# Optimization experiments

Measured on AMD Instinct MI355X. Metric: run time of the kernel, lower is better.

Reference implementation:

```python
"""One inference step of a 1-layer hybrid decoder trunk (Hymba-style parallel head groups).

Each layer: RMSNorm -> ONE combined input projection whose columns are partitioned between
  (A) a Mamba-2 SSD head group (32 heads x 64, 4 B/C groups, state 128, width-4 causal conv on x/B/C,
      per-token-exact chunked scan, D skip, SiLU z-gate + gated RMSNorm), and
  (B) a short gated convolution group (LFM2 style: y = B * conv3(C * h), times a SiLU gate path, RMSNorm),
concatenated -> ONE output projection -> residual add. Final RMSNorm. 16 learned meta tokens are
prepended to prompt sequences (their own leading partial chunk) and dropped from y_prompt.

Inputs:
  x_prompt (BATCH, SEQ, D_MODEL), x_sample (DEC_BATCH, DEC_SEQ, D_MODEL)
  state_ssm        (DEPTH, DEC_BATCH, SSD_HEADS, SSD_HEADDIM, SSD_STATE)  SSD recurrent state
  state_ssd_conv   (DEPTH, DEC_BATCH, SSD_CONV-1, D_XBC)  last 3 pre-conv x/B/C rows
  state_short_conv (DEPTH, DEC_BATCH, SC_CONV-1, D_SC)    last 2 pre-conv (C*h) rows
  weights (stacked over DEPTH).
Output tuple:
  (y_prompt (BATCH, SEQ, D_MODEL), y_sample (DEC_BATCH, DEC_SEQ, D_MODEL),
   ssm_prompt (DEPTH, BATCH, H, P, N), ssd_conv_prompt (DEPTH, BATCH, 3, D_XBC), short_conv_prompt (DEPTH, BATCH, 2, D_SC),
   ssm_sample (DEPTH, DEC_BATCH, H, P, N), ssd_conv_sample (DEPTH, DEC_BATCH, 3, D_XBC), short_conv_sample (DEPTH, DEC_BATCH, 2, D_SC))
"""
import math, functools
import jax, jax.numpy as jnp
from jax import lax

D_MODEL = 2048
BATCH = 4
SEQ = 2048
DEPTH = 1
DEC_BATCH = 128
DEC_SEQ = 1

N_META = 16
D_SSD = D_MODEL
SSD_HEADDIM = 64
SSD_HEADS = D_SSD // SSD_HEADDIM
SSD_GROUPS = 4
SSD_STATE = 128
SSD_CONV = 4
D_SC = D_MODEL
SC_CONV = 3
CHUNK = 128
EPS = 1e-5
D_GN = SSD_GROUPS * SSD_STATE
D_XBC = D_SSD + 2 * D_GN
D_MIX = D_SSD + D_SC
SPLITS = (D_SSD, D_SSD + D_XBC, D_SSD + D_XBC + SSD_HEADS,
          D_SSD + D_XBC + SSD_HEADS + D_SC, D_SSD + D_XBC + SSD_HEADS + 2 * D_SC,
          D_SSD + D_XBC + SSD_HEADS + 3 * D_SC)
D_IN_PROJ = D_SSD + D_XBC + SSD_HEADS + 4 * D_SC


def rmsnorm(x, g):
    xf = x.astype(jnp.float32)
    y = xf * lax.rsqrt(jnp.mean(xf * xf, axis=-1, keepdims=True) + EPS)
    return (y * g.astype(jnp.float32)).astype(x.dtype)


def causal_dwconv(x_full, w):
    k = w.shape[0]
    t = x_full.shape[1] - k + 1
    out = x_full[:, 0:t] * w[0]
    for i in range(1, k):
        out = out + x_full[:, i:i + t] * w[i]
    return out


def ssd_chunked(x, dt, a, bm, cm):
    b, L = x.shape[0], x.shape[1]
    nc = L // CHUNK
    r = SSD_HEADS // SSD_GROUPS
    xf = x.astype(jnp.float32).reshape(b, nc, CHUNK, SSD_GROUPS, r, SSD_HEADDIM)
    dtf = dt.reshape(b, nc, CHUNK, SSD_GROUPS, r)
    bf = bm.astype(jnp.float32).reshape(b, nc, CHUNK, SSD_GROUPS, SSD_STATE)
    cf = cm.astype(jnp.float32).reshape(b, nc, CHUNK, SSD_GROUPS, SSD_STATE)
    a_cs = jnp.cumsum(dtf * a.reshape(SSD_GROUPS, r), axis=2)
    xdt = xf * dtf[..., None]
    seg = a_cs[:, :, :, None] - a_cs[:, :, None]
    causal = jnp.tril(jnp.ones((CHUNK, CHUNK), dtype=bool))[:, :, None, None]
    decay = jnp.exp(jnp.where(causal, seg, -jnp.inf))
    cb = jnp.einsum('bclgn,bcsgn->bclsg', cf, bf)
    m = cb[..., None] * decay
    y_diag = jnp.einsum('bclsgr,bcsgrp->bclgrp', m, xdt)
    decay_end = jnp.exp(a_cs[:, :, -1:] - a_cs)
    states = jnp.einsum('bclgn,bclgr,bclgrp->bcgrpn', bf, decay_end, xdt)
    chunk_decay = jnp.exp(a_cs[:, :, -1])

    def step(s, inp):
        st, dc = inp
        return s * dc[..., None, None] + st, s

    s0 = jnp.zeros((b, SSD_GROUPS, r, SSD_HEADDIM, SSD_STATE), jnp.float32)
    s_fin, s_prev = lax.scan(step, s0, (jnp.moveaxis(states, 1, 0), jnp.moveaxis(chunk_decay, 1, 0)))
    s_prev = jnp.moveaxis(s_prev, 0, 1)
    y_off = jnp.einsum('bclgn,bcgrpn,bclgr->bclgrp', cf, s_prev, jnp.exp(a_cs))
    y = (y_diag + y_off).reshape(b, L, SSD_HEADS, SSD_HEADDIM)
    return y, s_fin.reshape(b, SSD_HEADS, SSD_HEADDIM, SSD_STATE)


def ssd_recurrent(x, dt, a, bm, cm, s0):
    b = x.shape[0]
    r = SSD_HEADS // SSD_GROUPS
    ar = a.reshape(SSD_GROUPS, r)

    def step(s, inp):
        xt, dtt, bt, ct = inp
        xt = xt.astype(jnp.float32).reshape(b, SSD_GROUPS, r, SSD_HEADDIM)
        dtt = dtt.reshape(b, SSD_GROUPS, r)
        s = s * jnp.exp(dtt * ar)[..., None, None] + jnp.einsum('bgrp,bgn->bgrpn', xt * dtt[..., None], bt.astype(jnp.float32))
        yt = jnp.einsum('bgrpn,bgn->bgrp', s, ct.astype(jnp.float32))
        return s, yt.reshape(b, SSD_HEADS, SSD_HEADDIM)

    s_init = s0.astype(jnp.float32).reshape(b, SSD_GROUPS, r, SSD_HEADDIM, SSD_STATE)
    xs_t = (jnp.moveaxis(x, 1, 0), jnp.moveaxis(dt, 1, 0), jnp.moveaxis(bm, 1, 0), jnp.moveaxis(cm, 1, 0))
    s_fin, ys = lax.scan(step, s_init, xs_t)
    return jnp.moveaxis(ys, 0, 1), s_fin.reshape(b, SSD_HEADS, SSD_HEADDIM, SSD_STATE)


def _mixer_layer(u, ssd_buf, sc_buf, ssm_state, norm_w, w_in, conv_ssd_w, conv_ssd_b, dt_bias, a_log,
                 d_skip, ssd_norm_w, conv_sc_w, sc_norm_w, w_out):
    b, t = u.shape[0], u.shape[1]
    hn = rmsnorm(u, norm_w)
    z_ssd, xbc, dt_raw, z_sc, b_sc, c_sc, h_sc = jnp.split(hn @ w_in, SPLITS, axis=-1)
    xbc_full = jnp.concatenate([ssd_buf.astype(xbc.dtype), xbc], axis=1)
    xbc_c = jax.nn.silu(causal_dwconv(xbc_full, conv_ssd_w) + conv_ssd_b)
    new_ssd_buf = xbc_full[:, -(SSD_CONV - 1):]
    xs = xbc_c[..., :D_SSD].reshape(b, t, SSD_HEADS, SSD_HEADDIM)
    bm = xbc_c[..., D_SSD:D_SSD + D_GN].reshape(b, t, SSD_GROUPS, SSD_STATE)
    cm = xbc_c[..., D_SSD + D_GN:].reshape(b, t, SSD_GROUPS, SSD_STATE)
    dt = jax.nn.softplus(dt_raw.astype(jnp.float32) + dt_bias.astype(jnp.float32))
    a = -jnp.exp(a_log.astype(jnp.float32))
    if ssm_state is None:
        pad = CHUNK - N_META
        padf = lambda v: jnp.pad(v, [(0, 0), (pad, 0)] + [(0, 0)] * (v.ndim - 2))
        y, new_state = ssd_chunked(padf(xs), padf(dt), a, padf(bm), padf(cm))
        y = y[:, pad:]
    else:
        y, new_state = ssd_recurrent(xs, dt, a, bm, cm, ssm_state)
    y = y + d_skip.astype(jnp.float32)[:, None] * xs.astype(jnp.float32)
    y = y.reshape(b, t, D_SSD) * jax.nn.silu(z_ssd.astype(jnp.float32))
    y_ssd = rmsnorm(y, ssd_norm_w).astype(u.dtype)
    v = c_sc * h_sc
    v_full = jnp.concatenate([sc_buf.astype(v.dtype), v], axis=1)
    new_sc_buf = v_full[:, -(SC_CONV - 1):]
    y_sc = b_sc * causal_dwconv(v_full, conv_sc_w)
    y_sc = rmsnorm(y_sc * jax.nn.silu(z_sc), sc_norm_w)
    out = jnp.concatenate([y_ssd, y_sc], axis=-1) @ w_out
    return u + out, new_state, new_ssd_buf, new_sc_buf


def setup_inputs(seed: int = 0) -> dict:
    key = jax.random.key(seed)
    ks = jax.random.split(key, 20)
    f32 = jnp.float32
    x_prompt = jax.random.normal(ks[0], (BATCH, SEQ, D_MODEL), f32)
    x_sample = jax.random.normal(ks[1], (DEC_BATCH, DEC_SEQ, D_MODEL), f32)
    state_ssm = 0.1 * jax.random.normal(ks[2], (DEPTH, DEC_BATCH, SSD_HEADS, SSD_HEADDIM, SSD_STATE), f32)
    state_ssd_conv = jax.random.normal(ks[3], (DEPTH, DEC_BATCH, SSD_CONV - 1, D_XBC), f32)
    state_short_conv = jax.random.normal(ks[4], (DEPTH, DEC_BATCH, SC_CONV - 1, D_SC), f32)
    meta_tokens = jax.random.normal(ks[5], (N_META, D_MODEL), f32)
    norm_w = 1.0 + 0.02 * jax.random.normal(ks[6], (DEPTH, D_MODEL), f32)
    w_in = jax.random.normal(ks[7], (DEPTH, D_MODEL, D_IN_PROJ), f32) * D_MODEL ** -0.5
    conv_ssd_w = jax.random.normal(ks[8], (DEPTH, SSD_CONV, D_XBC), f32) * SSD_CONV ** -0.5
    conv_ssd_b = 0.02 * jax.random.normal(ks[9], (DEPTH, D_XBC), f32)
    dt0 = jnp.exp(jax.random.uniform(ks[10], (DEPTH, SSD_HEADS), f32) * (math.log(0.1) - math.log(0.001)) + math.log(0.001))
    dt_bias = dt0 + jnp.log(-jnp.expm1(-dt0))
    a_log = jnp.log(jax.random.uniform(ks[11], (DEPTH, SSD_HEADS), f32, 1.0, 16.0))
    d_skip = 1.0 + 0.1 * jax.random.normal(ks[12], (DEPTH, SSD_HEADS), f32)
    ssd_norm_w = 1.0 + 0.02 * jax.random.normal(ks[13], (DEPTH, D_SSD), f32)
    conv_sc_w = jax.random.normal(ks[14], (DEPTH, SC_CONV, D_SC), f32) * SC_CONV ** -0.5
    sc_norm_w = 1.0 + 0.02 * jax.random.normal(ks[15], (DEPTH, D_SC), f32)
    w_out = jax.random.normal(ks[16], (DEPTH, D_MIX, D_MODEL), f32) * D_MIX ** -0.5
    final_norm_w = 1.0 + 0.02 * jax.random.normal(ks[17], (D_MODEL,), f32)
    return {"x_prompt": x_prompt, "x_sample": x_sample, "state_ssm": state_ssm,
            "state_ssd_conv": state_ssd_conv, "state_short_conv": state_short_conv,
            "meta_tokens": meta_tokens, "norm_w": norm_w, "w_in": w_in, "conv_ssd_w": conv_ssd_w,
            "conv_ssd_b": conv_ssd_b, "dt_bias": dt_bias, "a_log": a_log, "d_skip": d_skip,
            "ssd_norm_w": ssd_norm_w, "conv_sc_w": conv_sc_w, "sc_norm_w": sc_norm_w,
            "w_out": w_out, "final_norm_w": final_norm_w}


def reference(x_prompt, x_sample, state_ssm, state_ssd_conv, state_short_conv, meta_tokens, norm_w, w_in,
              conv_ssd_w, conv_ssd_b, dt_bias, a_log, d_skip, ssd_norm_w, conv_sc_w, sc_norm_w, w_out,
              final_norm_w):
    b_p = x_prompt.shape[0]
    meta = jnp.broadcast_to(meta_tokens.astype(x_prompt.dtype)[None], (b_p, N_META, D_MODEL))
    u_p = jnp.concatenate([meta, x_prompt], axis=1)
    u_s = x_sample
    ssm_p, cssd_p, csc_p, ssm_s, cssd_s, csc_s = [], [], [], [], [], []
    for l in range(DEPTH):
        lw = (norm_w[l], w_in[l], conv_ssd_w[l], conv_ssd_b[l], dt_bias[l], a_log[l], d_skip[l],
              ssd_norm_w[l], conv_sc_w[l], sc_norm_w[l], w_out[l])
        u_p, s1, c1, k1 = _mixer_layer(u_p, jnp.zeros((b_p, SSD_CONV - 1, D_XBC), u_p.dtype),
                                       jnp.zeros((b_p, SC_CONV - 1, D_SC), u_p.dtype), None, *lw)
        u_s, s2, c2, k2 = _mixer_layer(u_s, state_ssd_conv[l], state_short_conv[l], state_ssm[l], *lw)
        ssm_p.append(s1); cssd_p.append(c1); csc_p.append(k1)
        ssm_s.append(s2); cssd_s.append(c2); csc_s.append(k2)
    y_prompt = rmsnorm(u_p, final_norm_w)[:, N_META:]
    y_sample = rmsnorm(u_s, final_norm_w)
    return (y_prompt, y_sample, jnp.stack(ssm_p), jnp.stack(cssd_p), jnp.stack(csc_p),
            jnp.stack(ssm_s), jnp.stack(cssd_s), jnp.stack(csc_s))
```

## Files before the change

kernel.hip:

```cpp
#include <hip/hip_runtime.h>
#include <hip/hip_cooperative_groups.h>
#include <cstdio>
namespace cg = cooperative_groups;

#define LAS __attribute__((address_space(3)))
typedef unsigned short bf16_t;
typedef short bf16x8 __attribute__((ext_vector_type(8)));
typedef float f32x4 __attribute__((ext_vector_type(4)));
typedef float f32x16 __attribute__((ext_vector_type(16)));
typedef unsigned u32x4 __attribute__((ext_vector_type(4)));
typedef unsigned u32x2 __attribute__((ext_vector_type(2)));

#ifndef N_LAUNCH
#define N_LAUNCH 1
#endif
#define REP0 1
#define REP1 1
#define REP3 1
#define SCHED {0,5,0},{5,6,0}

constexpr int DM = 2048;
constexpr int SEQ = 2048, NB = 4, NS = 128, NMETA = 16;
constexpr int NPROJ = 13344;
constexpr int NP = 13568;
constexpr int MP = 8448;
constexpr int BROWS = 2064;
constexpr int ROW_S0 = 8256;
constexpr int ROW_END = 8384;
constexpr int YROW_S0 = 8192;
constexpr int DXBC = 3072;
constexpr int CZ = 0, CX = 2048, CBm = 4096, CCm = 4608, CZS = 5120, CBS = 7168, CCS = 9216, CHS = 11264, CDT = 13312;
constexpr int KO = 4096;
constexpr float EPS = 1e-5f;

// ... 5 lines not shown
constexpr size_t O_SSMS = O_SCP + (size_t)NB * 2 * DM;
constexpr size_t O_CSS = O_SSMS + (size_t)NS * 32 * 64 * 128;
constexpr size_t O_SCS = O_CSS + (size_t)NS * 3 * DXBC;

constexpr size_t WS_WIN = 0;
constexpr size_t WS_WOUT = WS_WIN + (size_t)NP * DM * 2;
constexpr size_t WS_HN = WS_WOUT + (size_t)DM * KO * 2;
constexpr size_t WS_PROJ = WS_HN + (size_t)MP * DM * 2;
constexpr size_t WS_YMIX = WS_PROJ + (size_t)MP * NP * 2;
constexpr size_t WS_SSQ1 = WS_YMIX + (size_t)MP * KO * 2;
constexpr size_t WS_SSQ2 = WS_SSQ1 + (size_t)MP * 4;
constexpr size_t WS_SSQ3 = WS_SSQ2 + (size_t)MP * 4;
constexpr size_t WS_SSQ4 = WS_SSQ3 + (size_t)8192 * 32 * 4;
constexpr size_t WS_XC = WS_SSQ4 + (size_t)128 * 128 * 4;
constexpr size_t WS_DTV = WS_XC + (size_t)MP * DXBC * 2;
constexpr size_t WS_END = WS_DTV + (size_t)MP * 32 * 4;

constexpr int LDS_BYTES = 147456;

struct Params {
    const float* x_prompt; const float* x_sample; const float* state_ssm; const float* state_ssd_conv; const float* state_short_conv;
    const float* meta; const float* norm_w; const float* w_in; const float* conv_ssd_w; const float* conv_ssd_b; const float* dt_bias;
    const float* a_log; const float* d_skip; const float* ssd_norm_w; const float* conv_sc_w; const float* sc_norm_w; const float* w_out;
    const float* final_norm_w;
    float* out; unsigned char* ws;
    int ph_lo, ph_hi, flags, pad;
};

__device__ __forceinline__ unsigned cvt_pk_bf16(float lo, float hi) { unsigned r; asm("v_cvt_pk_bf16_f32 %0, %1, %2" : "=v"(r) : "v"(lo), "v"(hi)); return r; }
__device__ __forceinline__ float bf_lo(unsigned u) { return __uint_as_float(u << 16); }
__device__ __forceinline__ float bf_hi(unsigned u) { return __uint_as_float(u & 0xffff0000u); }
// ... 33 lines not shown
    __device__ __forceinline__ void mid(f32x4 (&acc)[2][2][4][2], const Unit& u, int wr, int wc, int fr, int fq) const {}
    __device__ __forceinline__ void operator()(const f32x4 (&acc)[2][2][4][2], const Unit& u, int wr, int wc, int fr, int fq) const {
        const int row0 = u.pm * BM + wr * 64 + fr; const int col0 = u.pn * BM + wc * 32 + 8 * fq;
#pragma unroll
        for (int ai = 0; ai < 2; ++ai)
#pragma unroll
            for (int m = 0; m < 4; ++m) { bf16_t* rowp = O + (size_t)(row0 + ai * HALF + m * 16) * ldc + col0;
#pragma unroll
                for (int bj = 0; bj < 2; ++bj) { const f32x4 v0 = acc[ai][bj][m][0], v1 = acc[ai][bj][m][1];
                    u32x4 w; w.x = cvt_pk_bf16(v0[0], v0[1]); w.y = cvt_pk_bf16(v0[2], v0[3]); w.z = cvt_pk_bf16(v1[0], v1[1]); w.w = cvt_pk_bf16(v1[2], v1[3]);
                    *(u32x4*)(rowp + bj * HALF) = w; } }
    }
};
struct EpiOut {
    static constexpr bool PERM = false, MID = true;
    float* C; const float* resid; LAS const float* tab; float* part;
    __device__ __forceinline__ void mid(f32x4 (&acc)[2][2][4][2], const Unit& u, int wr, int wc, int fr, int fq) const {
#pragma unroll
        for (int ai = 0; ai < 2; ++ai)
#pragma unroll
            for (int m = 0; m < 4; ++m) { const float f = tab[wr * 64 + fr + ai * HALF + m * 16];
#pragma unroll
                for (int bj = 0; bj < 2; ++bj)
#pragma unroll
                    for (int n = 0; n < 2; ++n) acc[ai][bj][m][n] *= f;
                asm volatile("" ::: "memory"); }
    }
    __device__ __forceinline__ void operator()(const f32x4 (&acc)[2][2][4][2], const Unit& u, int wr, int wc, int fr, int fq) const {
        const int row0 = u.pm * BM + wr * 64 + fr, col0 = u.pn * BM + wc * 32 + 4 * fq;
#pragma unroll
        for (int ai = 0; ai < 2; ++ai)
#pragma unroll
            for (int m = 0; m < 4; ++m) { const int r = row0 + ai * HALF + m * 16;
                const float rs = tab[256 + wr * 64 + fr + ai * HALF + m * 16];
                const size_t off = (size_t)r * DM + col0; float ss = 0.f;
#pragma unroll
                for (int bj = 0; bj < 2; ++bj)
#pragma unroll
                    for (int n = 0; n < 2; ++n) { const f32x4 x = *(const f32x4*)(resid + off + bj * HALF + n * 16); const f32x4 v = acc[ai][bj][m][n] * rs + x;
                        *(f32x4*)(C + off + bj * HALF + n * 16) = v; ss += (v[0] * v[0] + v[1] * v[1]) + (v[2] * v[2] + v[3] * v[3]); }
                ss += __shfl_xor(ss, 16); ss += __shfl_xor(ss, 32);
                if (fq == 0) part[(size_t)r * 32 + u.pn * 4 + wc] = ss;
                asm volatile("" ::: "memory"); }
    }
};

template <class Epi>
__device__ __forceinline__ void gemm_phase(LAS unsigned char* lds, const Gemm g, const StaticOrder& S, const Epi& E) {
    const int tid = threadIdx.x, wid = __builtin_amdgcn_readfirstlane(tid >> 6), lane = tid & 63, wr = wid >> 2, wc = wid & 3, fr = lane & 15, fq = lane >> 4;
    const int K = g.K, nt = K / BK;
    unsigned voffA[2], voffB[2];
#pragma unroll
    for (int i = 0; i < 2; ++i) { int R, C; stage_rc(tid * 16 + i * 8192, R, C); const int Rb = Epi::PERM ? ((R & ~31) + perm32(R & 31)) : R;
        voffA[i] = (unsigned)(R * K + C) * 2u; voffB[i] = (unsigned)(Rb * K + C) * 2u; }
    const size_t kstep = (size_t)(BK * 2);
    const size_t hstep = (size_t)HALF * K * 2;
    const size_t tstep = 2 * hstep;
    const unsigned ldsw = (unsigned)wid * 1024u;
// ... 70 lines not shown
    if (wr == 0) PG8_BAR;
    PG8_BAR;
#undef PG8_SA
#undef PG8_SB
#undef PG8_STAGE
#undef PG8_LDA
#undef PG8_LDB
#undef PG8_MMA
#undef PG8_WAIT_V
#undef PG8_WAIT_L
#undef PG8_BAR
#undef PG8_SCHED
}
}

__device__ __forceinline__ void tr_tile(LAS unsigned char* lds, const float* __restrict__ src, int spitch, int scol0, int nvalid, int k0,
                                        bf16_t* __restrict__ dst, int dpitch, int n0, const float* __restrict__ sc0, const float* __restrict__ sc1) {
    const int tid = threadIdx.x;
    LAS unsigned* T = (LAS unsigned*)lds;
    const int nq = tid & 15, kp = tid >> 4;
#pragma unroll
    for (int pass = 0; pass < 2; ++pass) {
        const int kk = pass * 64 + kp * 2;
        const int kg = k0 + kk;
        f32x4 r0 = (f32x4){0.f, 0.f, 0.f, 0.f}, r1 = r0;
        if (nq * 4 < nvalid) {
            r0 = *(const f32x4*)(src + (size_t)kg * spitch + scol0 + nq * 4);
            r1 = *(const f32x4*)(src + (size_t)(kg + 1) * spitch + scol0 + nq * 4);
        }
        float s0 = 1.f, s1 = 1.f;
        if (sc0) { s0 = (kg < 2048) ? sc0[kg] : sc1[kg - 2048]; s1 = (kg + 1 < 2048) ? sc0[kg + 1] : sc1[kg + 1 - 2048]; }
#pragma unroll
        for (int j = 0; j < 4; ++j) T[(nq * 4 + j) * 68 + (kk >> 1)] = cvt_pk_bf16(r0[j] * s0, r1[j] * s1);
    }
    __syncthreads();
#pragma unroll
    for (int i = 0; i < 2; ++i) {
        const int ch = tid + i * 512; const int n = ch >> 4, c16 = ch & 15;
        const u32x4 v = *(const LAS u32x4*)(T + n * 68 + c16 * 4);
        *(u32x4*)(dst + (size_t)(n0 + n) * dpitch + k0 + c16 * 8) = v;
    }
    __syncthreads();
}

__device__ void p0_prep(const Params& p, LAS unsigned char* lds) {
    const int tid = threadIdx.x, lane = tid & 63, wid = tid >> 6;
    bf16_t* WinT = (bf16_t*)(p.ws + WS_WIN); bf16_t* WoutT = (bf16_t*)(p.ws + WS_WOUT); bf16_t* hn = (bf16_t*)(p.ws + WS_HN);
    { float* s1 = (float*)(p.ws + WS_SSQ1); for (int i = blockIdx.x * 512 + tid; i < 2 * MP; i += gridDim.x * 512) s1[i] = 0.f; }
    constexpr int T_IN = 212 * 16, T_OUT = 32 * 32;
    for (int t = blockIdx.x; t < T_IN + T_OUT; t += gridDim.x) {
        if (t < T_IN) {
            const int nt_ = t >> 4, kt = t & 15; const int n0 = nt_ * 64;
            int scol, nvalid;
            if (n0 < 5120) { scol = n0; nvalid = 64; }
            else if (n0 < 13312) { scol = n0 + 32; nvalid = 64; }
            else if (n0 == 13312) { scol = 5120; nvalid = 32; }
            else { scol = 0; nvalid = 0; }
            tr_tile(lds, p.w_in, NPROJ, scol, nvalid, kt * 128, WinT, DM, n0, nullptr, nullptr);
        } else {
            const int tt = t - T_IN; const int nt_ = tt >> 5, kt = tt & 31;
            tr_tile(lds, p.w_out, DM, nt_ * 64, 64, kt * 128, WoutT, KO, nt_ * 64, p.ssd_norm_w, p.sc_norm_w);
        }
    }
    const int gw = blockIdx.x * 8 + wid, nw = gridDim.x * 8;
    for (int r = gw; r < MP; r += nw) {
        bf16_t* o = hn + (size_t)r * DM;
        if (r >= ROW_END) {
#pragma unroll
            for (int i = 0; i < 8; ++i) *(u32x2*)(o + i * 256 + lane * 4) = (u32x2){0u, 0u};
            continue;
        }
        const float* src;
        if (r < ROW_S0) { const int bb = r / BROWS, q = r - bb * BROWS; src = q < NMETA ? p.meta + (size_t)q * DM : p.x_prompt + ((size_t)bb * SEQ + (q - NMETA)) * DM; }
        else src = p.x_sample + (size_t)(r - ROW_S0) * DM;
        f32x4 v[8]; float ss = 0.f;
#pragma unroll
// ... 115 lines not shown
            }
#pragma unroll
            for (int j = 0; j < 8; ++j) *(LAS u32x2*)(lds + L_BT + (n0 + j) * PIT + l0 * 2) = (u32x2){bt[j][0], bt[j][1]};
#pragma unroll
            for (int i = 0; i < 2; ++i) {
                const bool valid = (xl0 + i) >= lmin;
                const u32x4 vx = valid ? pX[i] : (u32x4){0u, 0u, 0u, 0u};
                const unsigned ws4[4] = {vx.x, vx.y, vx.z, vx.w};
#pragma unroll
                for (int j = 0; j < 8; ++j) { const unsigned q = (j & 1) ? (ws4[j >> 1] >> 16) : (ws4[j >> 1] & 0xffffu);
                    if (i & 1) xt[j] |= q << 16; else xt[j] = q; }
            }
#pragma unroll
            for (int j = 0; j < 8; ++j) *(LAS unsigned*)(lds + L_XT + (p0 + j) * PIT + xl0 * 2) = xt[j];
        }
        __syncthreads();
        f32x16 cb0, cb1;
#pragma unroll
        for (int i = 0; i < 16; ++i) { cb0[i] = 0.f; cb1[i] = 0.f; }
        const int st0 = 2 * (w & 1);
        if (c > 0) {
            if (st0 <= lt) {
#pragma unroll
                for (int ks = 0; ks < 8; ++ks) {
                    const bf16x8 a = *(const LAS bf16x8*)(lds + L_CS + (lt * 32 + r) * PIT + (ks * 16 + hh * 8) * 2);
                    const bf16x8 b0 = *(const LAS bf16x8*)(lds + L_BS + (st0 * 32 + r) * PIT + (ks * 16 + hh * 8) * 2);
                    cb0 = __builtin_amdgcn_mfma_f32_32x32x16_bf16(a, b0, cb0, 0, 0, 0);
                    if (st0 + 1 <= lt) { const bf16x8 b1 = *(const LAS bf16x8*)(lds + L_BS + ((st0 + 1) * 32 + r) * PIT + (ks * 16 + hh * 8) * 2);
                        cb1 = __builtin_amdgcn_mfma_f32_32x32x16_bf16(a, b1, cb1, 0, 0, 0); }
                }
            }
        }
        __syncthreads();
        if (c > 0 && st0 <= lt) {
#pragma unroll
            for (int i = 0; i < 16; ++i) { const int l = lt * 32 + (i & 3) + 8 * (i >> 2) + 4 * hh;
                *(LAS bf16_t*)(lds + L_BS + l * PIT + (st0 * 32 + r) * 2) = (bf16_t)(cvt_pk_bf16(cb0[i], 0.f) & 0xffffu);
                if (st0 + 1 <= lt) *(LAS bf16_t*)(lds + L_BS + l * PIT + ((st0 + 1) * 32 + r) * 2) = (bf16_t)(cvt_pk_bf16(cb1[i], 0.f) & 0xffffu); }
        }
        __syncthreads();
        if (c < 16) SSD_PREFETCH(rb + 128);
        float sd0 = 0.f, sd1 = 0.f;
        if (w == 1 && c < 16) scan_load(p, rb + 128, -3, h, sd0, sd1);
        u32x2 zr[4];
        if (c > 0) {
#pragma unroll
            for (int k = 0; k < 4; ++k) zr[k] = *(const u32x2*)(proj + (size_t)(rb + lt * 32 + r) * NP + CZ + h * 64 + pt * 32 + 8 * k + 4 * hh);
        }
        f32x16 aD, aO;
#pragma unroll
        for (int i = 0; i < 16; ++i) { aD[i] = 0.f; aO[i] = 0.f; }
        if (c > 0) {
            const int lrow = lt * 32 + r; const float acl = sm[F_ACS + buf * 128 + lrow];
            for (int ks = 0; ks < 2 * (lt + 1); ++ks) {
                const int s0 = ks * 16 + hh * 8;
                const u32x4 craw = *(const LAS u32x4*)(lds + L_BS + lrow * PIT + s0 * 2);
                float cbv[8]; unpack8(craw, cbv);
                const f32x4 as0 = *(const LAS f32x4*)(sm + F_ACS + buf * 128 + s0), as1 = *(const LAS f32x4*)(sm + F_ACS + buf * 128 + s0 + 4);
                const f32x4 dt0 = *(const LAS f32x4*)(sm + F_DT + buf * 128 + s0), dt1 = *(const LAS f32x4*)(sm + F_DT + buf * 128 + s0 + 4);
                float mv[8];
#pragma unroll
                for (int j = 0; j < 8; ++j) { const float as = j < 4 ? as0[j & 3] : as1[j & 3]; const float dd = j < 4 ? dt0[j & 3] : dt1[j & 3];
                    mv[j] = (s0 + j <= lrow) ? cbv[j] * __expf(acl - as) * dd : 0.f; }
// ... 80 lines not shown
#pragma unroll
        for (int k = 0; k < 6; ++k) { const int col = tid + 512 * k;
            const float raw = bf1(prow[CX + col]); const float s0 = cs[col], s1 = cs[DXBC + col], s2 = cs[2 * DXBC + col];
            const float a = p.conv_ssd_b[col] + p.conv_ssd_w[col] * s0 + p.conv_ssd_w[DXBC + col] * s1 + p.conv_ssd_w[2 * DXBC + col] * s2 + p.conv_ssd_w[3 * DXBC + col] * raw;
            xc[col] = silu_f(a);
            co[col] = s1; co[DXBC + col] = s2; co[2 * DXBC + col] = raw; }
        if (tid < 32) { const float d = softplus_f(bf1(prow[CDT + tid]) + p.dt_bias[tid]); dts[tid] = d; dAs[tid] = __expf(d * (-__expf(p.a_log[tid]))); }
    }
    __syncthreads();
    {
        const int g = w >> 1, q = lane & 31, half = lane >> 5;
        const f32x4 Bq = *(const LAS f32x4*)(xc + 2048 + g * 128 + 4 * q), Cq = *(const LAS f32x4*)(xc + 2560 + g * 128 + 4 * q);
        const float* sin = p.state_ssm + (size_t)j * 32 * 64 * 128; float* sout = p.out + O_SSMS + (size_t)j * 32 * 64 * 128;
        for (int hq = 0; hq < 4; ++hq) {
            const int h = 4 * w + hq; const float dtv = dts[h], dA = dAs[h], Dh = p.d_skip[h];
            for (int it0 = 0; it0 < 32; it0 += 8) {
                f32x4 sv[8];
#pragma unroll
                for (int u = 0; u < 8; ++u) { const int pp = 2 * (it0 + u) + half; sv[u] = __builtin_nontemporal_load((const f32x4*)(sin + ((size_t)h * 64 + pp) * 128 + 4 * q)); }
#pragma unroll
                for (int u = 0; u < 8; ++u) { const int pp = 2 * (it0 + u) + half; const float xv = xc[h * 64 + pp]; const float xd = xv * dtv;
                    const f32x4 sn = sv[u] * dA + Bq * xd;
                    __builtin_nontemporal_store(sn, (f32x4*)(sout + ((size_t)h * 64 + pp) * 128 + 4 * q));
                    float yp = (sn[0] * Cq[0] + sn[1] * Cq[1]) + (sn[2] * Cq[2] + sn[3] * Cq[3]);
#pragma unroll
                    for (int o = 16; o >= 1; o >>= 1) yp += __shfl_xor(yp, o);
                    if (q == 0) yv[h * 64 + pp] = yp + Dh * xv; }
            }
        }
    }
    __syncthreads();
    {
        const int c0 = tid * 4; const u32x2 zz = *(const u32x2*)(prow + CZ + c0);
        const float z[4] = {bf_lo(zz.x), bf_hi(zz.x), bf_lo(zz.y), bf_hi(zz.y)};
        float gv[4]; float ss = 0.f;
#pragma unroll
// ... 26 lines not shown
    const bf16_t* proj = (const bf16_t*)(p.ws + WS_PROJ);
    bf16_t* ymix = (bf16_t*)(p.ws + WS_YMIX);
    float* ssq2 = (float*)(p.ws + WS_SSQ2);
    const int t0 = item * 64; const int b = t0 >> 11, tpos = t0 & 2047;
    const int pr0 = t0 + NMETA * (b + 1);
    const int c0 = w * 256 + lane * 4;
    const f32x4 w0 = *(const f32x4*)(p.conv_sc_w + c0), w1 = *(const f32x4*)(p.conv_sc_w + DM + c0), w2 = *(const f32x4*)(p.conv_sc_w + 2 * DM + c0);
    f32x4 vm2, vm1;
    {
        const int g2 = pr0 - 2, g1 = pr0 - 1;
        const u32x2 c2 = *(const u32x2*)(proj + (size_t)g2 * NP + CCS + c0), h2 = *(const u32x2*)(proj + (size_t)g2 * NP + CHS + c0);
        const u32x2 c1 = *(const u32x2*)(proj + (size_t)g1 * NP + CCS + c0), h1 = *(const u32x2*)(proj + (size_t)g1 * NP + CHS + c0);
        vm2 = (f32x4){bf_lo(c2.x) * bf_lo(h2.x), bf_hi(c2.x) * bf_hi(h2.x), bf_lo(c2.y) * bf_lo(h2.y), bf_hi(c2.y) * bf_hi(h2.y)};
        vm1 = (f32x4){bf_lo(c1.x) * bf_lo(h1.x), bf_hi(c1.x) * bf_hi(h1.x), bf_lo(c1.y) * bf_lo(h1.y), bf_hi(c1.y) * bf_hi(h1.y)};
    }
    for (int i0 = 0; i0 < 64; i0 += 4) {
        u32x2 zz[4], bb[4], cc[4], hh[4];
#pragma unroll
        for (int u = 0; u < 4; ++u) { const bf16_t* pr = proj + (size_t)(pr0 + i0 + u) * NP + c0;
            zz[u] = *(const u32x2*)(pr + CZS); bb[u] = *(const u32x2*)(pr + CBS); cc[u] = *(const u32x2*)(pr + CCS); hh[u] = *(const u32x2*)(pr + CHS); }
#pragma unroll
        for (int u = 0; u < 4; ++u) { const int t = t0 + i0 + u;
            const f32x4 v = (f32x4){bf_lo(cc[u].x) * bf_lo(hh[u].x), bf_hi(cc[u].x) * bf_hi(hh[u].x), bf_lo(cc[u].y) * bf_lo(hh[u].y), bf_hi(cc[u].y) * bf_hi(hh[u].y)};
            const f32x4 z = (f32x4){bf_lo(zz[u].x), bf_hi(zz[u].x), bf_lo(zz[u].y), bf_hi(zz[u].y)};
            const f32x4 bv = (f32x4){bf_lo(bb[u].x), bf_hi(bb[u].x), bf_lo(bb[u].y), bf_hi(bb[u].y)};
            const f32x4 cv = w0 * vm2 + w1 * vm1 + w2 * v;
            f32x4 y; float ss = 0.f;
#pragma unroll
            for (int k = 0; k < 4; ++k) { y[k] = bv[k] * cv[k] * silu_f(z[k]); ss += y[k] * y[k]; }
            ss = wave_sum(ss);
            if (lane == 0) atomicAdd(ssq2 + t, ss);
            u32x2 pk; pk.x = cvt_pk_bf16(y[0], y[1]); pk.y = cvt_pk_bf16(y[2], y[3]);
            *(u32x2*)(ymix + (size_t)t * KO + 2048 + c0) = pk;
            if ((t & 2047) == 2047) { float* so = p.out + O_SCP + (size_t)b * 2 * DM; *(f32x4*)(so + c0) = vm1; *(f32x4*)(so + DM + c0) = v; }
            vm2 = vm1; vm1 = v; }
    }
    if (tpos == 2048 - 64) {
        float* co = p.out + O_CSP + (size_t)b * 3 * DXBC;
        for (int i = tid; i < 3 * DXBC; i += 512) { const int rr = i / DXBC, col = i - rr * DXBC; co[i] = bf1(proj[(size_t)(b * BROWS + NMETA + 2045 + rr) * NP + CX + col]); }
    }
}

__device__ void sample_outproj(const Params& p, LAS unsigned char* lds) {
    const int tid = threadIdx.x, lane = tid & 63, w = tid >> 6;
    const bf16_t* ymix = (const bf16_t*)(p.ws + WS_YMIX); const bf16_t* WoutT = (const bf16_t*)(p.ws + WS_WOUT);
    float* part = (float*)(p.ws + WS_SSQ4);
    const int strip = blockIdx.x >> 1, rhalf = blockIdx.x & 1; const int n0 = strip * 16;
    const int rg = w & 3, kh = w >> 2;
    const int fr = lane & 15, fq = lane >> 4;
    const bf16_t* ap = ymix + (size_t)(YROW_S0 + rhalf * 64 + rg * 16 + fr) * KO + kh * 2048 + fq * 8;
    const bf16_t* bp = WoutT + (size_t)(n0 + fr) * KO + kh * 2048 + fq * 8;
    f32x4 acc = (f32x4){0.f, 0.f, 0.f, 0.f};
    for (int ks = 0; ks < 64; ks += 16) {
        bf16x8 a[16], b[16];
#pragma unroll
        for (int u = 0; u < 16; ++u) { a[u] = *(const bf16x8*)(ap + (ks + u) * 32); b[u] = *(const bf16x8*)(bp + (ks + u) * 32); }
#pragma unroll
        for (int u = 0; u < 16; ++u) acc = __builtin_amdgcn_mfma_f32_16x16x32_bf16(a[u], b[u], acc, 0, 0, 0);
    }
    LAS f32x4* ex = (LAS f32x4*)lds;
    if (kh == 1) ex[rg * 64 + lane] = acc;
    __syncthreads();
    if (kh == 0) {
        acc += ex[rg * 64 + lane];
#pragma unroll
        for (int i = 0; i < 4; ++i) { const int srow = rhalf * 64 + rg * 16 + fq * 4 + i; const size_t o = (size_t)srow * DM + n0 + fr;
            const float v = acc[i] + p.x_sample[o]; p.out[O_YS + o] = v;
            float q = v * v;
#pragma unroll
            for (int s = 8; s >= 1; s >>= 1) q += __shfl_xor(q, s);
            if (fr == 0) part[srow * 128 + strip] = q; }
    }
    __syncthreads();
}

__device__ void p4_final(const Params& p) {
    const int tid = threadIdx.x, lane = tid & 63, wid = tid >> 6;
    const float* s3 = (const float*)(p.ws + WS_SSQ3); const float* s4 = (const float*)(p.ws + WS_SSQ4);
    const int gw = blockIdx.x * 8 + wid, nw = gridDim.x * 8;
    for (int r = gw; r < 8192 + 128; r += nw) {
        float ss; float* o;
        if (r < 8192) { ss = lane < 32 ? s3[(size_t)r * 32 + lane] : 0.f; o = p.out + O_YP + (size_t)r * DM; }
        else { const int sr = r - 8192; ss = s4[sr * 128 + lane] + s4[sr * 128 + 64 + lane]; o = p.out + O_YS + (size_t)sr * DM; }
        ss = wave_sum(ss);
        const float rs = __builtin_amdgcn_rsqf(ss * (1.0f / 2048.f) + EPS);
#pragma unroll
        for (int i = 0; i < 8; ++i) { const f32x4 v = *(const f32x4*)(o + i * 256 + lane * 4); const f32x4 wv = *(const f32x4*)(p.final_norm_w + i * 256 + lane * 4);
            *(f32x4*)(o + i * 256 + lane * 4) = v * rs * wv; }
    }
}

__global__ void __launch_bounds__(512, 2) hymba_fwd(Params p) {
    extern __shared__ __attribute__((aligned(16))) unsigned char lds_raw[];
    LAS unsigned char* lds = (LAS unsigned char*)lds_raw;
    cg::grid_group grid = cg::this_grid();
    const int lo = p.ph_lo, hi = p.ph_hi;
#ifdef ONLY
#define IN(k) ((k) == ONLY && lo <= (k) && (k) < hi)
#else
#define IN(k) (lo <= (k) && (k) < hi)
#endif
#define SEAM(k) do { if (IN(k) && IN((k) + 1)) grid.sync(); } while (0)
    if (IN(0)) p0_prep(p, lds);
    SEAM(0);
    if (IN(1)) {
        pg8::Gemm g{(const bf16_t*)(p.ws + WS_HN), (const bf16_t*)(p.ws + WS_WIN), MP, NP, DM};
        pg8::StaticOrder S; S.init(MP, NP, (int)gridDim.x, (int)blockIdx.x);
        pg8::EpiProj E{(bf16_t*)(p.ws + WS_PROJ), NP};
        pg8::gemm_phase<pg8::EpiProj>(lds, g, S, E);
    }
    SEAM(1);
    if (IN(2)) conv_pre(p);
    SEAM(2);
    if (IN(3)) {
        const int it = blockIdx.x;
        if (it < 128) { if (!(p.flags & 8)) ssd_item(p, lds, it); }
        else { if (!(p.flags & 4)) decode_item(p, lds, it - 128); if (!(p.flags & 16)) sc_item(p, it - 128); }
    }
    SEAM(3);
    if (IN(4)) {
        if (!(p.flags & 1)) sample_outproj(p, lds);
        pg8::Gemm g{(const bf16_t*)(p.ws + WS_YMIX), (const bf16_t*)(p.ws + WS_WOUT), 8192, DM, KO};
        pg8::StaticOrder S; S.init(8192, DM, (int)gridDim.x, (int)blockIdx.x);
        LAS float* tab = (LAS float*)(lds + pg8::STAGE_BYTES);
        { pg8::Unit u0; S.next(0, u0);
          if (threadIdx.x < 256) { const int r = u0.pm * 256 + threadIdx.x; const float s1 = ((const float*)(p.ws + WS_SSQ1))[r], s2 = ((const float*)(p.ws + WS_SSQ2))[r];
              const float q1 = s1 * (1.0f / 2048.f) + EPS, q2 = s2 * (1.0f / 2048.f) + EPS;
              tab[threadIdx.x] = __builtin_sqrtf(q2 / q1); tab[256 + threadIdx.x] = __builtin_amdgcn_rsqf(q2); }
          __syncthreads(); }
        pg8::EpiOut E{p.out + O_YP, p.x_prompt, tab, (float*)(p.ws + WS_SSQ3)};
        if (!(p.flags & 2)) pg8::gemm_phase<pg8::EpiOut>(lds, g, S, E);
    }
    SEAM(4);
    if (IN(5)) p4_final(p);
#undef IN
#undef SEAM
}

extern "C" void kernel_launch(void* const* d_in, const int* in_sizes, int n_in, void* d_out, int out_size, void* d_ws, size_t ws_size, hipStream_t stream) {
    static int grid = 0;
    if (grid == 0) {
        int dev = 0, cus = 0, per_cu = 0;
        hipGetDevice(&dev); hipDeviceGetAttribute(&cus, hipDeviceAttributeMultiprocessorCount, dev);
        hipFuncSetAttribute((const void*)hymba_fwd, hipFuncAttributeMaxDynamicSharedMemorySize, LDS_BYTES);
        hipOccupancyMaxActiveBlocksPerMultiprocessor(&per_cu, (const void*)hymba_fwd, 512, LDS_BYTES);
// ... 28 lines not shown
```

Measured before the change: 946.5 us.

## Use XCD-hierarchical grid barrier, fuse all phases, move residual into final norm

Replaces cooperative grid.sync seams with a custom two-level atomic barrier (per-XCD counters then a top-level counter) and runs all six phases in one launch schedule. It also moves the residual add and sum-of-squares out of the output-projection epilogue into the final RMSNorm pass. Weight transposition is software-pipelined with nontemporal loads, some loads in the SSD scan are hoisted before a barrier, and a few unroll depths are raised. The custom barrier adds spin/timeout risk and dependence on hardware XCC id registers, and the final pass now re-reads the residual inputs.

```diff
diff --git a/kernel.hip b/kernel.hip
--- a/kernel.hip
+++ b/kernel.hip
@@ -17,7 +17,7 @@
 #define REP0 1
 #define REP1 1
 #define REP3 1
-#define SCHED {0,5,0},{5,6,0}
+#define SCHED {0,6,0}
 
 constexpr int DM = 2048;
 constexpr int SEQ = 2048, NB = 4, NS = 128, NMETA = 16;
@@ -53,7 +53,8 @@
 constexpr size_t WS_SSQ4 = WS_SSQ3 + (size_t)8192 * 32 * 4;
 constexpr size_t WS_XC = WS_SSQ4 + (size_t)128 * 128 * 4;
 constexpr size_t WS_DTV = WS_XC + (size_t)MP * DXBC * 2;
-constexpr size_t WS_END = WS_DTV + (size_t)MP * 32 * 4;
+constexpr size_t WS_BAR = WS_DTV + (size_t)MP * 32 * 4;
+constexpr size_t WS_END = WS_BAR + 16384;
 
 constexpr int LDS_BYTES = 147456;
 
@@ -117,7 +118,7 @@
 };
 struct EpiOut {
     static constexpr bool PERM = false, MID = true;
-    float* C; const float* resid; LAS const float* tab; float* part;
+    float* C; LAS const float* tab;
     __device__ __forceinline__ void mid(f32x4 (&acc)[2][2][4][2], const Unit& u, int wr, int wc, int fr, int fq) const {
 #pragma unroll
         for (int ai = 0; ai < 2; ++ai)
@@ -126,8 +127,7 @@
 #pragma unroll
                 for (int bj = 0; bj < 2; ++bj)
 #pragma unroll
-                    for (int n = 0; n < 2; ++n) acc[ai][bj][m][n] *= f;
-                asm volatile("" ::: "memory"); }
+                    for (int n = 0; n < 2; ++n) acc[ai][bj][m][n] *= f; }
     }
     __device__ __forceinline__ void operator()(const f32x4 (&acc)[2][2][4][2], const Unit& u, int wr, int wc, int fr, int fq) const {
         const int row0 = u.pm * BM + wr * 64 + fr, col0 = u.pn * BM + wc * 32 + 4 * fq;
@@ -136,15 +136,11 @@
 #pragma unroll
             for (int m = 0; m < 4; ++m) { const int r = row0 + ai * HALF + m * 16;
                 const float rs = tab[256 + wr * 64 + fr + ai * HALF + m * 16];
-                const size_t off = (size_t)r * DM + col0; float ss = 0.f;
+                float* rowp = C + (size_t)r * DM + col0;
 #pragma unroll
                 for (int bj = 0; bj < 2; ++bj)
 #pragma unroll
-                    for (int n = 0; n < 2; ++n) { const f32x4 x = *(const f32x4*)(resid + off + bj * HALF + n * 16); const f32x4 v = acc[ai][bj][m][n] * rs + x;
-                        *(f32x4*)(C + off + bj * HALF + n * 16) = v; ss += (v[0] * v[0] + v[1] * v[1]) + (v[2] * v[2] + v[3] * v[3]); }
-                ss += __shfl_xor(ss, 16); ss += __shfl_xor(ss, 32);
-                if (fq == 0) part[(size_t)r * 32 + u.pn * 4 + wc] = ss;
-                asm volatile("" ::: "memory"); }
+                    for (int n = 0; n < 2; ++n) *(f32x4*)(rowp + bj * HALF + n * 16) = acc[ai][bj][m][n] * rs; }
     }
 };
 
@@ -245,52 +241,76 @@
 }
 }
 
-__device__ __forceinline__ void tr_tile(LAS unsigned char* lds, const float* __restrict__ src, int spitch, int scol0, int nvalid, int k0,
-                                        bf16_t* __restrict__ dst, int dpitch, int n0, const float* __restrict__ sc0, const float* __restrict__ sc1) {
-    const int tid = threadIdx.x;
+struct TrTile { const float* src; int spitch, scol0, nvalid, k0; bf16_t* dst; int dpitch, n0; const float* sc0; const float* sc1; };
+__device__ __forceinline__ TrTile tr_desc(const Params& p, int t) {
+    constexpr int T_IN = 212 * 16;
+    TrTile d;
+    if (t < T_IN) {
+        const int nt_ = t >> 4, kt = t & 15; const int n0 = nt_ * 64;
+        int scol, nvalid;
+        if (n0 < 5120) { scol = n0; nvalid = 64; }
+        else if (n0 < 13312) { scol = n0 + 32; nvalid = 64; }
+        else if (n0 == 13312) { scol = 5120; nvalid = 32; }
+        else { scol = 0; nvalid = 0; }
+        d.src = p.w_in; d.spitch = NPROJ; d.scol0 = scol; d.nvalid = nvalid; d.k0 = kt * 128; d.dst = (bf16_t*)(p.ws + WS_WIN); d.dpitch = DM; d.n0 = n0; d.sc0 = nullptr; d.sc1 = nullptr;
+    } else {
+        const int tt = t - T_IN; const int nt_ = tt >> 5, kt = tt & 31;
+        d.src = p.w_out; d.spitch = DM; d.scol0 = nt_ * 64; d.nvalid = 64; d.k0 = kt * 128; d.dst = (bf16_t*)(p.ws + WS_WOUT); d.dpitch = KO; d.n0 = nt_ * 64; d.sc0 = p.ssd_norm_w; d.sc1 = p.sc_norm_w;
+    }
+    return d;
+}
+__device__ __forceinline__ void tr_load(const TrTile& d, f32x4 (&r)[2][2], float (&sc)[2][2]) {
+    const int tid = threadIdx.x, nq = tid & 15, kp = tid >> 4;
+#pragma unroll
+    for (int pass = 0; pass < 2; ++pass) {
+        const int kg = d.k0 + pass * 64 + kp * 2;
+        r[pass][0] = (f32x4){0.f, 0.f, 0.f, 0.f}; r[pass][1] = r[pass][0];
+        if (nq * 4 < d.nvalid) {
+            r[pass][0] = __builtin_nontemporal_load((const f32x4*)(d.src + (size_t)kg * d.spitch + d.scol0 + nq * 4));
+            r[pass][1] = __builtin_nontemporal_load((const f32x4*)(d.src + (size_t)(kg + 1) * d.spitch + d.scol0 + nq * 4));
+        }
+        sc[pass][0] = 1.f; sc[pass][1] = 1.f;
+        if (d.sc0) { sc[pass][0] = (kg < 2048) ? d.sc0[kg] : d.sc1[kg - 2048]; sc[pass][1] = (kg + 1 < 2048) ? d.sc0[kg + 1] : d.sc1[kg + 1 - 2048]; }
+    }
+}
+__device__ __forceinline__ void tr_store(LAS unsigned char* lds, const TrTile& d, const f32x4 (&r)[2][2], const float (&sc)[2][2]) {
+    const int tid = threadIdx.x, nq = tid & 15, kp = tid >> 4;
     LAS unsigned* T = (LAS unsigned*)lds;
-    const int nq = tid & 15, kp = tid >> 4;
-#pragma unroll
-    for (int pass = 0; pass < 2; ++pass) {
-        const int kk = pass * 64 + kp * 2;
-        const int kg = k0 + kk;
-        f32x4 r0 = (f32x4){0.f, 0.f, 0.f, 0.f}, r1 = r0;
-        if (nq * 4 < nvalid) {
-            r0 = *(const f32x4*)(src + (size_t)kg * spitch + scol0 + nq * 4);
-            r1 = *(const f32x4*)(src + (size_t)(kg + 1) * spitch + scol0 + nq * 4);
-        }
-        float s0 = 1.f, s1 = 1.f;
-        if (sc0) { s0 = (kg < 2048) ? sc0[kg] : sc1[kg - 2048]; s1 = (kg + 1 < 2048) ? sc0[kg + 1] : sc1[kg + 1 - 2048]; }
-#pragma unroll
-        for (int j = 0; j < 4; ++j) T[(nq * 4 + j) * 68 + (kk >> 1)] = cvt_pk_bf16(r0[j] * s0, r1[j] * s1);
-    }
+#pragma unroll
+    for (int pass = 0; pass < 2; ++pass)
+#pragma unroll
+        for (int j = 0; j < 4; ++j) T[(nq * 4 + j) * 68 + pass * 32 + kp] = cvt_pk_bf16(r[pass][0][j] * sc[pass][0], r[pass][1][j] * sc[pass][1]);
     __syncthreads();
 #pragma unroll
     for (int i = 0; i < 2; ++i) {
         const int ch = tid + i * 512; const int n = ch >> 4, c16 = ch & 15;
         const u32x4 v = *(const LAS u32x4*)(T + n * 68 + c16 * 4);
-        *(u32x4*)(dst + (size_t)(n0 + n) * dpitch + k0 + c16 * 8) = v;
+        *(u32x4*)(d.dst + (size_t)(d.n0 + n) * d.dpitch + d.k0 + c16 * 8) = v;
     }
     __syncthreads();
 }
 
 __device__ void p0_prep(const Params& p, LAS unsigned char* lds) {
     const int tid = threadIdx.x, lane = tid & 63, wid = tid >> 6;
-    bf16_t* WinT = (bf16_t*)(p.ws + WS_WIN); bf16_t* WoutT = (bf16_t*)(p.ws + WS_WOUT); bf16_t* hn = (bf16_t*)(p.ws + WS_HN);
+    bf16_t* hn = (bf16_t*)(p.ws + WS_HN);
     { float* s1 = (float*)(p.ws + WS_SSQ1); for (int i = blockIdx.x * 512 + tid; i < 2 * MP; i += gridDim.x * 512) s1[i] = 0.f; }
-    constexpr int T_IN = 212 * 16, T_OUT = 32 * 32;
-    for (int t = blockIdx.x; t < T_IN + T_OUT; t += gridDim.x) {
-        if (t < T_IN) {
-            const int nt_ = t >> 4, kt = t & 15; const int n0 = nt_ * 64;
-            int scol, nvalid;
-            if (n0 < 5120) { scol = n0; nvalid = 64; }
-            else if (n0 < 13312) { scol = n0 + 32; nvalid = 64; }
-            else if (n0 == 13312) { scol = 5120; nvalid = 32; }
-            else { scol = 0; nvalid = 0; }
-            tr_tile(lds, p.w_in, NPROJ, scol, nvalid, kt * 128, WinT, DM, n0, nullptr, nullptr);
-        } else {
-            const int tt = t - T_IN; const int nt_ = tt >> 5, kt = tt & 31;
-            tr_tile(lds, p.w_out, DM, nt_ * 64, 64, kt * 128, WoutT, KO, nt_ * 64, p.ssd_norm_w, p.sc_norm_w);
+    constexpr int T_ALL = 212 * 16 + 32 * 32;
+    {
+        int t = blockIdx.x;
+        TrTile dc = tr_desc(p, t < T_ALL ? t : 0);
+        f32x4 rc[2][2]; float sc[2][2];
+        if (t < T_ALL) tr_load(dc, rc, sc);
+        while (t < T_ALL) {
+            const int tn = t + gridDim.x;
+            TrTile dn = tr_desc(p, tn < T_ALL ? tn : 0);
+            f32x4 rn[2][2]; float sn[2][2];
+            if (tn < T_ALL) tr_load(dn, rn, sn);
+            tr_store(lds, dc, rc, sc);
+            dc = dn; t = tn;
+#pragma unroll
+            for (int a = 0; a < 2; ++a)
+#pragma unroll
+                for (int b = 0; b < 2; ++b) { rc[a][b] = rn[a][b]; sc[a][b] = sn[a][b]; }
         }
     }
     const int gw = blockIdx.x * 8 + wid, nw = gridDim.x * 8;
@@ -436,6 +456,14 @@
 #pragma unroll
             for (int j = 0; j < 8; ++j) *(LAS unsigned*)(lds + L_XT + (p0 + j) * PIT + xl0 * 2) = xt[j];
         }
+        u32x2 zr[4];
+        if (c > 0) {
+#pragma unroll
+            for (int k = 0; k < 4; ++k) zr[k] = *(const u32x2*)(proj + (size_t)(rb + lt * 32 + r) * NP + CZ + h * 64 + pt * 32 + 8 * k + 4 * hh);
+        }
+        float sd0 = 0.f, sd1 = 0.f;
+        if (w == 1 && c < 16) scan_load(p, rb + 128, -3, h, sd0, sd1);
+        if (c < 16) SSD_PREFETCH(rb + 128);
         __syncthreads();
         f32x16 cb0, cb1;
 #pragma unroll
@@ -461,14 +489,6 @@
                 if (st0 + 1 <= lt) *(LAS bf16_t*)(lds + L_BS + l * PIT + ((st0 + 1) * 32 + r) * 2) = (bf16_t)(cvt_pk_bf16(cb1[i], 0.f) & 0xffffu); }
         }
         __syncthreads();
-        if (c < 16) SSD_PREFETCH(rb + 128);
-        float sd0 = 0.f, sd1 = 0.f;
-        if (w == 1 && c < 16) scan_load(p, rb + 128, -3, h, sd0, sd1);
-        u32x2 zr[4];
-        if (c > 0) {
-#pragma unroll
-            for (int k = 0; k < 4; ++k) zr[k] = *(const u32x2*)(proj + (size_t)(rb + lt * 32 + r) * NP + CZ + h * 64 + pt * 32 + 8 * k + 4 * hh);
-        }
         f32x16 aD, aO;
 #pragma unroll
         for (int i = 0; i < 16; ++i) { aD[i] = 0.f; aO[i] = 0.f; }
@@ -579,12 +599,12 @@
         const float* sin = p.state_ssm + (size_t)j * 32 * 64 * 128; float* sout = p.out + O_SSMS + (size_t)j * 32 * 64 * 128;
         for (int hq = 0; hq < 4; ++hq) {
             const int h = 4 * w + hq; const float dtv = dts[h], dA = dAs[h], Dh = p.d_skip[h];
-            for (int it0 = 0; it0 < 32; it0 += 8) {
-                f32x4 sv[8];
-#pragma unroll
-                for (int u = 0; u < 8; ++u) { const int pp = 2 * (it0 + u) + half; sv[u] = __builtin_nontemporal_load((const f32x4*)(sin + ((size_t)h * 64 + pp) * 128 + 4 * q)); }
-#pragma unroll
-                for (int u = 0; u < 8; ++u) { const int pp = 2 * (it0 + u) + half; const float xv = xc[h * 64 + pp]; const float xd = xv * dtv;
+            for (int it0 = 0; it0 < 32; it0 += 16) {
+                f32x4 sv[16];
+#pragma unroll
+                for (int u = 0; u < 16; ++u) { const int pp = 2 * (it0 + u) + half; sv[u] = __builtin_nontemporal_load((const f32x4*)(sin + ((size_t)h * 64 + pp) * 128 + 4 * q)); }
+#pragma unroll
+                for (int u = 0; u < 16; ++u) { const int pp = 2 * (it0 + u) + half; const float xv = xc[h * 64 + pp]; const float xd = xv * dtv;
                     const f32x4 sn = sv[u] * dA + Bq * xd;
                     __builtin_nontemporal_store(sn, (f32x4*)(sout + ((size_t)h * 64 + pp) * 128 + 4 * q));
                     float yp = (sn[0] * Cq[0] + sn[1] * Cq[1]) + (sn[2] * Cq[2] + sn[3] * Cq[3]);
@@ -641,13 +661,13 @@
         vm2 = (f32x4){bf_lo(c2.x) * bf_lo(h2.x), bf_hi(c2.x) * bf_hi(h2.x), bf_lo(c2.y) * bf_lo(h2.y), bf_hi(c2.y) * bf_hi(h2.y)};
         vm1 = (f32x4){bf_lo(c1.x) * bf_lo(h1.x), bf_hi(c1.x) * bf_hi(h1.x), bf_lo(c1.y) * bf_lo(h1.y), bf_hi(c1.y) * bf_hi(h1.y)};
     }
-    for (int i0 = 0; i0 < 64; i0 += 4) {
-        u32x2 zz[4], bb[4], cc[4], hh[4];
-#pragma unroll
-        for (int u = 0; u < 4; ++u) { const bf16_t* pr = proj + (size_t)(pr0 + i0 + u) * NP + c0;
+    for (int i0 = 0; i0 < 64; i0 += 8) {
+        u32x2 zz[8], bb[8], cc[8], hh[8];
+#pragma unroll
+        for (int u = 0; u < 8; ++u) { const bf16_t* pr = proj + (size_t)(pr0 + i0 + u) * NP + c0;
             zz[u] = *(const u32x2*)(pr + CZS); bb[u] = *(const u32x2*)(pr + CBS); cc[u] = *(const u32x2*)(pr + CCS); hh[u] = *(const u32x2*)(pr + CHS); }
 #pragma unroll
-        for (int u = 0; u < 4; ++u) { const int t = t0 + i0 + u;
+        for (int u = 0; u < 8; ++u) { const int t = t0 + i0 + u;
             const f32x4 v = (f32x4){bf_lo(cc[u].x) * bf_lo(hh[u].x), bf_hi(cc[u].x) * bf_hi(hh[u].x), bf_lo(cc[u].y) * bf_lo(hh[u].y), bf_hi(cc[u].y) * bf_hi(hh[u].y)};
             const f32x4 z = (f32x4){bf_lo(zz[u].x), bf_hi(zz[u].x), bf_lo(zz[u].y), bf_hi(zz[u].y)};
             const f32x4 bv = (f32x4){bf_lo(bb[u].x), bf_hi(bb[u].x), bf_lo(bb[u].y), bf_hi(bb[u].y)};
@@ -671,7 +691,6 @@
 __device__ void sample_outproj(const Params& p, LAS unsigned char* lds) {
     const int tid = threadIdx.x, lane = tid & 63, w = tid >> 6;
     const bf16_t* ymix = (const bf16_t*)(p.ws + WS_YMIX); const bf16_t* WoutT = (const bf16_t*)(p.ws + WS_WOUT);
-    float* part = (float*)(p.ws + WS_SSQ4);
     const int strip = blockIdx.x >> 1, rhalf = blockIdx.x & 1; const int n0 = strip * 16;
     const int rg = w & 3, kh = w >> 2;
     const int fr = lane & 15, fq = lane >> 4;
@@ -691,30 +710,90 @@
     if (kh == 0) {
         acc += ex[rg * 64 + lane];
 #pragma unroll
-        for (int i = 0; i < 4; ++i) { const int srow = rhalf * 64 + rg * 16 + fq * 4 + i; const size_t o = (size_t)srow * DM + n0 + fr;
-            const float v = acc[i] + p.x_sample[o]; p.out[O_YS + o] = v;
-            float q = v * v;
-#pragma unroll
-            for (int s = 8; s >= 1; s >>= 1) q += __shfl_xor(q, s);
-            if (fr == 0) part[srow * 128 + strip] = q; }
+        for (int i = 0; i < 4; ++i) { const int srow = rhalf * 64 + rg * 16 + fq * 4 + i; p.out[O_YS + (size_t)srow * DM + n0 + fr] = acc[i]; }
     }
     __syncthreads();
 }
 
 __device__ void p4_final(const Params& p) {
     const int tid = threadIdx.x, lane = tid & 63, wid = tid >> 6;
-    const float* s3 = (const float*)(p.ws + WS_SSQ3); const float* s4 = (const float*)(p.ws + WS_SSQ4);
     const int gw = blockIdx.x * 8 + wid, nw = gridDim.x * 8;
+    f32x4 fw[8];
+#pragma unroll
+    for (int i = 0; i < 8; ++i) fw[i] = *(const f32x4*)(p.final_norm_w + i * 256 + lane * 4);
     for (int r = gw; r < 8192 + 128; r += nw) {
-        float ss; float* o;
-        if (r < 8192) { ss = lane < 32 ? s3[(size_t)r * 32 + lane] : 0.f; o = p.out + O_YP + (size_t)r * DM; }
-        else { const int sr = r - 8192; ss = s4[sr * 128 + lane] + s4[sr * 128 + 64 + lane]; o = p.out + O_YS + (size_t)sr * DM; }
+        float* o = r < 8192 ? p.out + O_YP + (size_t)r * DM : p.out + O_YS + (size_t)(r - 8192) * DM;
+        const float* x = r < 8192 ? p.x_prompt + (size_t)r * DM : p.x_sample + (size_t)(r - 8192) * DM;
+        f32x4 v[8]; float ss = 0.f;
+#pragma unroll
+        for (int i = 0; i < 8; ++i) { const f32x4 a = *(const f32x4*)(o + i * 256 + lane * 4), b = __builtin_nontemporal_load((const f32x4*)(x + i * 256 + lane * 4)); v[i] = a + b;
+            ss += (v[i][0] * v[i][0] + v[i][1] * v[i][1]) + (v[i][2] * v[i][2] + v[i][3] * v[i][3]); }
         ss = wave_sum(ss);
         const float rs = __builtin_amdgcn_rsqf(ss * (1.0f / 2048.f) + EPS);
 #pragma unroll
-        for (int i = 0; i < 8; ++i) { const f32x4 v = *(const f32x4*)(o + i * 256 + lane * 4); const f32x4 wv = *(const f32x4*)(p.final_norm_w + i * 256 + lane * 4);
-            *(f32x4*)(o + i * 256 + lane * 4) = v * rs * wv; }
-    }
+        for (int i = 0; i < 8; ++i) __builtin_nontemporal_store(v[i] * rs * fw[i], (f32x4*)(o + i * 256 + lane * 4));
+    }
+}
+
+#define XB_TMO      128
+#define XB_XCNT(j)  (256  + 64 * (j))
+#define XB_XSUB(j)  (1280 + 64 * (j))
+#define XB_XGEN(j)  (2304 + 64 * (j))
+#define XB_TOP      3328
+#define XB_TOPGEN   3392
+#define XCD_BAR_WORDS 3456
+#define XB_SPIN_CAP (1u << 18)
+__device__ __forceinline__ unsigned xb_ld(unsigned* p)              { return __hip_atomic_load(p, __ATOMIC_RELAXED, __HIP_MEMORY_SCOPE_AGENT); }
+__device__ __forceinline__ unsigned xb_add(unsigned* p, unsigned v) { return __hip_atomic_fetch_add(p, v, __ATOMIC_RELAXED, __HIP_MEMORY_SCOPE_AGENT); }
+__device__ __forceinline__ unsigned xb_xcc_id() { return (unsigned)__builtin_amdgcn_s_getreg((3 << 11) | 20) & 0xFu; }
+#define XB_SPIN(cond, bar) do { unsigned _sp = 0; while (cond) { __builtin_amdgcn_s_sleep(1); \
+    if ((++_sp & 255u) == 0u) { if (xb_ld(&(bar)[XB_TMO])) break; if (_sp > XB_SPIN_CAP) { atomicAdd(&(bar)[XB_TMO], 1u); break; } } } } while (0)
+struct XcdBarrier { unsigned* bar; unsigned x; volatile LAS unsigned* st; };
+__device__ __forceinline__ XcdBarrier xcd_barrier_post(unsigned* bar, volatile LAS unsigned* st) {
+    XcdBarrier b; b.bar = bar; b.x = xb_xcc_id(); b.st = st;
+    if (threadIdx.x == 0) (void)xb_add(&bar[XB_XCNT(b.x)], 1u);
+    return b;
+}
+__device__ __forceinline__ void xcd_barrier_complete(unsigned* bar, unsigned x, unsigned& nloc, unsigned& nx) {
+    const unsigned G = gridDim.x * gridDim.y * gridDim.z;
+    unsigned sum, cnt, mine, sp = 0u;
+    for (;;) {
+        sum = 0u; cnt = 0u; mine = 0u;
+#pragma unroll
+        for (unsigned j = 0; j < 16; ++j) { const unsigned c = xb_ld(&bar[XB_XCNT(j)]); sum += c; cnt += (c > 0u) ? 1u : 0u; mine = (j == x) ? c : mine; }
+        if (sum == G) break;
+        __builtin_amdgcn_s_sleep(1);
+        if ((++sp & 255u) == 0u) { if (xb_ld(&bar[XB_TMO])) break; if (sp > XB_SPIN_CAP) { atomicAdd(&bar[XB_TMO], 1u); break; } }
+    }
+    nloc = mine > 0u ? mine : 1u; nx = cnt > 0u ? cnt : 1u;
+}
+__device__ __forceinline__ void xcd_barrier(const XcdBarrier& b) {
+    asm volatile("s_waitcnt vmcnt(0)" ::: "memory");
+    __syncthreads();
+    if (threadIdx.x == 0) {
+        unsigned* bar = b.bar;
+        __builtin_amdgcn_s_waitcnt(0);
+        unsigned nloc = b.st[0], nx = b.st[1];
+        if (nloc == 0u) { xcd_barrier_complete(bar, b.x, nloc, nx); b.st[0] = nloc; b.st[1] = nx; }
+        const unsigned old = xb_add(&bar[XB_XSUB(b.x)], 1u);
+        const unsigned gen = old / nloc;
+        if (old + 1u == (gen + 1u) * nloc) {
+            __builtin_amdgcn_fence(__ATOMIC_RELEASE, "agent");
+            asm volatile("s_waitcnt vmcnt(0)" ::: "memory");
+            const unsigned og = xb_add(&bar[XB_TOP], 1u);
+            const unsigned tg = og / nx;
+            if (og + 1u == (tg + 1u) * nx) xb_add(&bar[XB_TOPGEN], 1u);
+            else XB_SPIN(xb_ld(&bar[XB_TOPGEN]) == tg, bar);
+            __builtin_amdgcn_fence(__ATOMIC_ACQUIRE, "agent");
+            xb_add(&bar[XB_XGEN(b.x)], 1u);
+            asm volatile("s_waitcnt vmcnt(0)" ::: "memory");
+        } else {
+            XB_SPIN(xb_ld(&bar[XB_XGEN(b.x)]) == gen, bar);
+            __builtin_amdgcn_fence(__ATOMIC_ACQUIRE, "agent");
+            asm volatile("s_waitcnt vmcnt(0)" ::: "memory");
+        }
+    }
+    __syncthreads();
 }
 
 __global__ void __launch_bounds__(512, 2) hymba_fwd(Params p) {
@@ -727,9 +806,19 @@
 #else
 #define IN(k) (lo <= (k) && (k) < hi)
 #endif
-#define SEAM(k) do { if (IN(k) && IN((k) + 1)) grid.sync(); } while (0)
-    if (IN(0)) p0_prep(p, lds);
-    SEAM(0);
+#define SEAM(k) do { if (IN(k) && IN((k) + 1)) xcd_barrier(xb); } while (0)
+    unsigned* barw = (unsigned*)(p.ws + WS_BAR);
+    XcdBarrier xb; xb.bar = barw; xb.x = 0; xb.st = (volatile LAS unsigned*)(lds + LDS_BYTES - 16);
+    if (IN(0)) {
+        if (blockIdx.x == 0) for (int i = threadIdx.x; i < 3456; i += 512) barw[i] = 0u;
+        p0_prep(p, lds);
+    }
+    if (IN(0) && IN(1)) {
+        grid.sync();
+        if (threadIdx.x < 4) ((volatile LAS unsigned*)(lds + LDS_BYTES - 16))[threadIdx.x] = 0u;
+        __syncthreads();
+        xb = xcd_barrier_post(barw, (volatile LAS unsigned*)(lds + LDS_BYTES - 16));
+    }
     if (IN(1)) {
         pg8::Gemm g{(const bf16_t*)(p.ws + WS_HN), (const bf16_t*)(p.ws + WS_WIN), MP, NP, DM};
         pg8::StaticOrder S; S.init(MP, NP, (int)gridDim.x, (int)blockIdx.x);
@@ -755,7 +844,7 @@
               const float q1 = s1 * (1.0f / 2048.f) + EPS, q2 = s2 * (1.0f / 2048.f) + EPS;
               tab[threadIdx.x] = __builtin_sqrtf(q2 / q1); tab[256 + threadIdx.x] = __builtin_amdgcn_rsqf(q2); }
           __syncthreads(); }
-        pg8::EpiOut E{p.out + O_YP, p.x_prompt, tab, (float*)(p.ws + WS_SSQ3)};
+        pg8::EpiOut E{p.out + O_YP, tab};
         if (!(p.flags & 2)) pg8::gemm_phase<pg8::EpiOut>(lds, g, S, E);
     }
     SEAM(4);
```

Result: faster. 829.6 us (-12.3%).
